# Kernel tuning notes

Hardware: AMD Instinct MI355X
Metric: run time of the kernel (lower is better)

The kernel has to match this reference:

```python
import math
import jax, jax.numpy as jnp
from jax import lax

D_MODEL = 1024
BATCH = 8
SEQ = 2048
DEPTH = 2

GRID_W = 64
CTX_LEN = 256
N_MIXERS = 2
N_HYENA = (DEPTH + 1) // 2
N_RGLRU = DEPTH // 2
D_FF = 2816
N_MOD = 9
MACARON = 0.5
NORM_EPS = 1e-6
POS_BASE = 10000.0
HY_WIDTH = D_MODEL
HY_SHORT = 3
HY_EMB = 33
HY_BANDS = (HY_EMB - 1) // 2
HY_FILTER_HIDDEN = 64
HY_FAST_DECAY = 0.3
HY_SLOW_DECAY = 1.5
HY_DECAY_TARGET = 1e-2
RG_WIDTH = D_MODEL
RG_HEADS = 4
RG_BLOCK = RG_WIDTH // RG_HEADS
RG_CONV = 4
RG_C = 8.0


F32 = jnp.float32


def rmsnorm(x, g):
    xf = x.astype(F32)
    y = xf * lax.rsqrt(jnp.mean(xf * xf, axis=-1, keepdims=True) + NORM_EPS)
    return (y * g.astype(F32)).astype(x.dtype)


def modulate(x, shift, scale):
    return x * (1 + scale) + shift


def dwconv(u, w, b):
    K = w.shape[0]
    L = u.shape[1]
    lo = (K - 1) // 2
    hi = K - 1 - lo
    up = jnp.pad(u, ((0, 0), (lo, hi), (0, 0)))
    out = b
    for k in range(K):
        out = out + up[:, k:k + L] * w[k]
    return out


def grid_pos_embed(L):
    rows = L // GRID_W
    row = jnp.repeat(jnp.arange(rows, dtype=F32), GRID_W)
    col = jnp.tile(jnp.arange(GRID_W, dtype=F32), rows)
    quarter = D_MODEL // 4
    omega = POS_BASE ** (-jnp.arange(quarter, dtype=F32) / quarter)
    def emb(p):
        ang = p[:, None] * omega[None]
        return jnp.concatenate([jnp.sin(ang), jnp.cos(ang)], axis=-1)
    return jnp.concatenate([emb(row), emb(col)], axis=-1)


def ffn_sublayer(x, shift, scale, gate, g_pre, g_post, w1, w3, w2):
    h = modulate(rmsnorm(x, g_pre), shift, scale)
    y = (jax.nn.silu(h @ w1) * (h @ w3)) @ w2
    return x + MACARON * gate * rmsnorm(y, g_post)


def hyena_filters(L, fw0, fb0, fw1, fb1, fw2, fb2, freq, fwout):
    t = jnp.linspace(0.0, 1.0, L, dtype=F32)[:, None]
    w = 2.0 * math.pi * jnp.arange(L, dtype=F32)[:, None] / L
    f = jnp.linspace(1e-4, HY_BANDS - 1, HY_BANDS, dtype=F32)[None]
    phase = f * w
    z = jnp.concatenate([t, jnp.cos(phase), -jnp.sin(phase)], axis=-1)
    hdn = jnp.sin(freq[0] * (z @ fw0 + fb0))
    hdn = jnp.sin(freq[1] * (hdn @ fw1 + fb1))
    hdn = jnp.sin(freq[2] * (hdn @ fw2 + fb2))
    filt = (hdn @ fwout).astype(F32)
    max_decay = math.log(HY_DECAY_TARGET) / HY_FAST_DECAY
    min_decay = math.log(HY_DECAY_TARGET) / HY_SLOW_DECAY
    deltas = jnp.abs(jnp.linspace(min_decay, max_decay, HY_WIDTH, dtype=F32))
    decay = jnp.exp(-t * deltas[None])
    return filt[:, :HY_WIDTH] * decay, filt[:, HY_WIDTH:] * decay


def bidir_long_conv(u, h_fwd, h_bwd, bias):
    L = u.shape[1]
    filt_circ = jnp.concatenate([h_fwd, jnp.zeros_like(h_fwd[:1]), h_bwd[:0:-1]], axis=0)
    k_f = jnp.fft.rfft(filt_circ, n=2 * L, axis=0)
    uf = u.astype(F32)
    u_f = jnp.fft.rfft(uf, n=2 * L, axis=1)
    y = jnp.fft.irfft(u_f * k_f[None], n=2 * L, axis=1)[:, :L]
    return (y + uf * bias.astype(F32)).astype(u.dtype)


def hyena_mixer(h, w_in, b_in, conv_w, conv_b, fw0, fb0, fw1, fb1, fw2, fb2, freq, fwout,
                filt_bias, w_out, b_out):
    L = h.shape[1]
    u = dwconv(h @ w_in + b_in, conv_w, conv_b)
    x0, x1, v = jnp.split(u, 3, axis=-1)
    h_fwd, h_bwd = hyena_filters(L, fw0, fb0, fw1, fb1, fw2, fb2, freq, fwout)
    y = x0 * bidir_long_conv(x1 * v, h_fwd, h_bwd, filt_bias)
    return y @ w_out + b_out


def rglru_coeffs(xc, wa, ba, wi, bi, lam):
    B, L, R = xc.shape
    xh = xc.reshape(B, L, RG_HEADS, RG_BLOCK)
    r = jax.nn.sigmoid((jnp.einsum('blhi,hij->blhj', xh, wa).reshape(B, L, R) + ba).astype(F32))
    i = jax.nn.sigmoid((jnp.einsum('blhi,hij->blhj', xh, wi).reshape(B, L, R) + bi).astype(F32))
    log_a = -RG_C * r * jax.nn.softplus(-lam.astype(F32))
    a = jnp.exp(log_a)
    b = jnp.sqrt(-jnp.expm1(2.0 * log_a)) * i * xc.astype(F32)
    return a, b


def linear_scan(a, b, h0, reverse):
    if h0 is not None:
        first = -1 if reverse else 0
        b = b.at[:, first].add(a[:, first] * h0)
    def combine(left, right):
        a_l, b_l = left
        a_r, b_r = right
        return a_r * a_l, a_r * b_l + b_r
    _, hs = lax.associative_scan(combine, (a, b), axis=1, reverse=reverse)
    return hs


def rglru_mixer(h_c, h_l, ctx_out, w_in, b_in, conv_w, conv_b, wa, ba, wi, bi, lam, w_out, b_out):
    def project(h):
        u = h @ w_in + b_in
        gate_br, rec_br = jnp.split(u, 2, axis=-1)
        return gate_br, dwconv(rec_br, conv_w, conv_b)
    g_c, xc_c = project(h_c)
    g_l, xc_l = project(h_l)
    y_l = 0.0
    y_c = 0.0
    for d, rev in enumerate((False, True)):
        a_c, b_c = rglru_coeffs(xc_c, wa[d], ba[d], wi[d], bi[d], lam[d])
        hs_c = linear_scan(a_c, b_c, None, rev)
        h_end = hs_c[:, 0] if rev else hs_c[:, -1]
        a_l, b_l = rglru_coeffs(xc_l, wa[d], ba[d], wi[d], bi[d], lam[d])
        y_l = y_l + linear_scan(a_l, b_l, h_end, rev)
        if ctx_out:
            y_c = y_c + hs_c
    out_l = ((y_l * jax.nn.gelu(g_l)) @ w_out + b_out).astype(h_l.dtype)
    out_c = ((y_c * jax.nn.gelu(g_c)) @ w_out + b_out).astype(h_c.dtype) if ctx_out else None
    return out_l, out_c


def setup_inputs(seed: int = 0) -> dict:
    key = jax.random.key(seed)
    ks = iter(jax.random.split(key, 64))
    def nrm(shape, scale):
        return jax.random.normal(next(ks), shape, F32) * scale
    D, F, R = D_MODEL, D_FF, RG_WIDTH
    H3 = 3 * HY_WIDTH
    FO = HY_FILTER_HIDDEN
    a_init = jax.random.uniform(next(ks), (N_RGLRU, 2, R), F32, 0.9, 0.999) ** (1.0 / RG_C)
    return {
        "x": nrm((BATCH, SEQ, D), 1.0),
        "c": nrm((BATCH, D), 1.0),
        "ctx": nrm((BATCH, CTX_LEN, D), 1.0),
        "c_ctx": nrm((D,), 1.0),
        "ada_w": nrm((DEPTH, D, N_MOD * D), D ** -0.5),
        "ada_b": nrm((DEPTH, N_MOD * D), 0.01),
        "norm_g": 1.0 + nrm((DEPTH, 6, D), 0.05),
        "ffn_w1": nrm((DEPTH, 2, D, F), D ** -0.5),
        "ffn_w3": nrm((DEPTH, 2, D, F), D ** -0.5),
        "ffn_w2": nrm((DEPTH, 2, F, D), F ** -0.5),
        "hy_w_in": nrm((N_HYENA, D, H3), D ** -0.5),
        "hy_b_in": nrm((N_HYENA, H3), 0.01),
        "hy_conv_w": nrm((N_HYENA, HY_SHORT, H3), HY_SHORT ** -0.5),
        "hy_conv_b": nrm((N_HYENA, H3), 0.01),
        "hy_fw0": nrm((N_HYENA, HY_EMB, FO), HY_EMB ** -0.5),
        "hy_fb0": nrm((N_HYENA, FO), 0.1),
        "hy_fw1": nrm((N_HYENA, FO, FO), FO ** -0.5),
        "hy_fb1": nrm((N_HYENA, FO), 0.1),
        "hy_fw2": nrm((N_HYENA, FO, FO), FO ** -0.5),
        "hy_fb2": nrm((N_HYENA, FO), 0.1),
        "hy_freq": 1.0 + nrm((N_HYENA, 3, FO), 0.05),
        "hy_fwout": nrm((N_HYENA, FO, 2 * HY_WIDTH), FO ** -0.5),
        "hy_filt_bias": nrm((N_HYENA, HY_WIDTH), 1.0),
        "hy_w_out": nrm((N_HYENA, HY_WIDTH, D), HY_WIDTH ** -0.5),
        "hy_b_out": nrm((N_HYENA, D), 0.01),
        "rg_w_in": nrm((N_RGLRU, D, 2 * R), D ** -0.5),
        "rg_b_in": nrm((N_RGLRU, 2 * R), 0.01),
        "rg_conv_w": nrm((N_RGLRU, RG_CONV, R), RG_CONV ** -0.5),
        "rg_conv_b": nrm((N_RGLRU, R), 0.01),
        "rg_wa": nrm((N_RGLRU, 2, RG_HEADS, RG_BLOCK, RG_BLOCK), RG_BLOCK ** -0.5),
        "rg_ba": nrm((N_RGLRU, 2, R), 0.01),
        "rg_wi": nrm((N_RGLRU, 2, RG_HEADS, RG_BLOCK, RG_BLOCK), RG_BLOCK ** -0.5),
        "rg_bi": nrm((N_RGLRU, 2, R), 0.01),
        "rg_lam": jnp.log(a_init) - jnp.log1p(-a_init),
        "rg_w_out": nrm((N_RGLRU, R, D), R ** -0.5),
        "rg_b_out": nrm((N_RGLRU, D), 0.01),
    }


def reference(x, c, ctx, c_ctx, ada_w, ada_b, norm_g, ffn_w1, ffn_w3, ffn_w2,
              hy_w_in, hy_b_in, hy_conv_w, hy_conv_b, hy_fw0, hy_fb0, hy_fw1, hy_fb1,
              hy_fw2, hy_fb2, hy_freq, hy_fwout, hy_filt_bias, hy_w_out, hy_b_out,
              rg_w_in, rg_b_in, rg_conv_w, rg_conv_b, rg_wa, rg_ba, rg_wi, rg_bi, rg_lam,
              rg_w_out, rg_b_out):
    L = x.shape[1]
    x = x + grid_pos_embed(L).astype(x.dtype)[None]
    s = ctx
    for i in range(DEPTH):
        kind = i % N_MIXERS
        j = i // N_MIXERS
        last = i == DEPTH - 1
        ctx_out = not last
        ctx_in = ctx_out or kind == 1
        g = norm_g[i]
        mod_l = jnp.split((jax.nn.silu(c) @ ada_w[i] + ada_b[i])[:, None, :], N_MOD, axis=-1)
        x = ffn_sublayer(x, mod_l[0], mod_l[1], mod_l[2], g[0], g[1],
                         ffn_w1[i, 0], ffn_w3[i, 0], ffn_w2[i, 0])
        if ctx_in:
            mod_c = jnp.split(jax.nn.silu(c_ctx) @ ada_w[i] + ada_b[i], N_MOD, axis=-1)
            s = ffn_sublayer(s, mod_c[0], mod_c[1], mod_c[2], g[0], g[1],
                             ffn_w1[i, 0], ffn_w3[i, 0], ffn_w2[i, 0])
            h_c = modulate(rmsnorm(s, g[2]), mod_c[3], mod_c[4])
        h_l = modulate(rmsnorm(x, g[2]), mod_l[3], mod_l[4])
        if kind == 0:
            hp = (hy_w_in[j], hy_b_in[j], hy_conv_w[j], hy_conv_b[j], hy_fw0[j], hy_fb0[j],
                  hy_fw1[j], hy_fb1[j], hy_fw2[j], hy_fb2[j], hy_freq[j], hy_fwout[j],
                  hy_filt_bias[j], hy_w_out[j], hy_b_out[j])
            y_l = hyena_mixer(h_l, *hp)
            y_c = hyena_mixer(h_c, *hp) if ctx_out else None
        else:
            y_l, y_c = rglru_mixer(h_c, h_l, ctx_out, rg_w_in[j], rg_b_in[j], rg_conv_w[j],
                                   rg_conv_b[j], rg_wa[j], rg_ba[j], rg_wi[j], rg_bi[j],
                                   rg_lam[j], rg_w_out[j], rg_b_out[j])
        x = x + mod_l[5] * rmsnorm(y_l, g[3])
        x = ffn_sublayer(x, mod_l[6], mod_l[7], mod_l[8], g[4], g[5],
                         ffn_w1[i, 1], ffn_w3[i, 1], ffn_w2[i, 1])
        if ctx_out:
            s = s + mod_c[5] * rmsnorm(y_c, g[3])
            s = ffn_sublayer(s, mod_c[6], mod_c[7], mod_c[8], g[4], g[5],
                             ffn_w1[i, 1], ffn_w3[i, 1], ffn_w2[i, 1])
    return x
```

## Files before the change

### kernel.hip

```cpp
#include <hip/hip_runtime.h>
#include <hip/hip_cooperative_groups.h>
#include <cstdio>
#include <cstdint>
namespace cg = cooperative_groups;

#define LAS __attribute__((address_space(3)))
typedef unsigned short bf16_t;
typedef short bf16x8 __attribute__((ext_vector_type(8)));
typedef float f32x4 __attribute__((ext_vector_type(4)));
typedef float f32x2 __attribute__((ext_vector_type(2)));
typedef unsigned u32x4 __attribute__((ext_vector_type(4)));
typedef unsigned u32x2 __attribute__((ext_vector_type(2)));

constexpr int T_ALL = 18432, T_LAT = 16384, DM = 1024, FF = 2816, SEQ = 2048, CTXL = 256, NB = 8;
constexpr int LDS_MAIN = 131072;
constexpr int LDS_BYTES = LDS_MAIN + 16;
constexpr int NPHASE = 26;
#define REPEAT_MASK 0u
constexpr size_t OFF_XS = 0;
constexpr size_t OFF_Y = OFF_XS + 8388608;
constexpr size_t OFF_H = OFF_Y + 37748736;
constexpr size_t OFF_BIG = OFF_H + 37748736;
constexpr size_t OFF_W = OFF_BIG + 113246208;
constexpr size_t OFF_MOD = OFF_W + 42991616;
// ... 163 lines not shown
                u32x4 w; w.x = cvt_pk_bf16(v[0], v[1]); w.y = cvt_pk_bf16(v[2], v[3]); w.z = cvt_pk_bf16(v[4], v[5]); w.w = cvt_pk_bf16(v[6], v[7]);
                *(u32x4*)rowp = w;
            }
    }
};
struct EpiBf16 {
    static constexpr bool PERM = true;
    bf16_t* O; int ldc; const float* cbias; const float* rbias; int split_cols; size_t split_stride; bf16_t* P;
    __device__ __forceinline__ void operator()(const f32x4 (&acc)[2][2][4][2], const Unit& u, int wr, int wc, int fr, int fq) const {
        const int row0 = u.pm * BM + wr * 64 + fr; int colt = u.pn * BM; bf16_t* base = O;
        const bool part = u.ks > 0;
        if (part) base = P + (size_t)(u.ks - 1) * (2048 * DM) - (size_t)T_LAT * ldc;
        if (split_cols) { const int t = colt / split_cols; base += (size_t)t * split_stride; colt -= t * split_cols; }
        const int col0 = colt + wc * 32 + 8 * fq, bcol0 = u.pn * BM + wc * 32 + 8 * fq;
        f32x4 bv[2][2];
#pragma unroll
        for (int bj = 0; bj < 2; ++bj)
#pragma unroll
            for (int n = 0; n < 2; ++n) bv[bj][n] = (cbias && !part) ? *(const f32x4*)(cbias + bcol0 + bj * HALF + 4 * n) : (f32x4){0.f, 0.f, 0.f, 0.f};
#pragma unroll
        for (int ai = 0; ai < 2; ++ai)
#pragma unroll
            for (int m = 0; m < 4; ++m) {
                const int row = row0 + ai * HALF + m * 16;
                const float rb = rbias ? rbias[row] : 0.f;
                bf16_t* rowp = base + (size_t)row * ldc + col0;
#pragma unroll
                for (int bj = 0; bj < 2; ++bj) { f32x4 v0 = acc[ai][bj][m][0] + bv[bj][0] + rb, v1 = acc[ai][bj][m][1] + bv[bj][1] + rb;
                    u32x4 w; w.x = cvt_pk_bf16(v0[0], v0[1]); w.y = cvt_pk_bf16(v0[2], v0[3]); w.z = cvt_pk_bf16(v1[0], v1[1]); w.w = cvt_pk_bf16(v1[2], v1[3]);
                    *(u32x4*)(rowp + bj * HALF) = w; }
            }
    }
};
struct EpiGate {
    static constexpr bool PERM = false;
    unsigned* GA0; unsigned* GA1; const bf16_t* XC; const float* ba; const float* bi; const float* lam;
    __device__ __forceinline__ void operator()(const f32x4 (&acc)[2][2][4][2], const Unit& u, int wr, int wc, int fr, int fq) const {
        const int row0 = u.pm * BM + wr * 64 + fr;
        const int ch0 = (u.pn >> 2) * 256 + (u.pn & 3) * 64 + wc * 16 + fq * 4;
#pragma unroll
        for (int d = 0; d < 2; ++d) {
            unsigned* GA = d ? GA1 : GA0;
#pragma unroll
            for (int ai = 0; ai < 2; ++ai)
#pragma unroll
                for (int m = 0; m < 4; ++m) {
                    const int row = row0 + ai * HALF + m * 16;
                    const f32x4 bav = *(const f32x4*)(ba + d * DM + ch0), biv = *(const f32x4*)(bi + d * DM + ch0), spv = *(const f32x4*)(lam + d * DM + ch0);
                    const u32x2 xr = *(const u32x2*)(XC + (size_t)row * DM + ch0);
                    const float xc[4] = {bf2f(xr.x & 0xffffu), bf2f(xr.x >> 16), bf2f(xr.y & 0xffffu), bf2f(xr.y >> 16)};
                    u32x4 w;
#pragma unroll
                    for (int j = 0; j < 4; ++j) {
                        const float rr = sigmoidf_(acc[ai][d][m][0][j] + bav[j]);
                        const float ii = sigmoidf_(acc[ai][d][m][1][j] + biv[j]);
                        const float la = rr * spv[j];
                        const float bb = sqrtf(fmaxf(1.0f - __expf(2.0f * la), 0.f)) * ii * xc[j];
                        w[j] = cvt_pk_bf16(la, bb);
                    }
                    *(u32x4*)(GA + (size_t)row * DM + ch0) = w;
                    asm volatile("" ::: "memory");
                }
        }
    }
};
}

__device__ __forceinline__ void convT_tile(LAS unsigned char* lds, const float* src, int N, int K, bf16_t* dst, int mode, int aux, int tile) {
    LAS float* t = (LAS float*)lds;
    const int ntn = N / 256, tk = tile / ntn, tn = tile % ntn, k0 = tk * 64, n0 = tn * 256, tid = threadIdx.x;
    {
        const int kk = tid >> 6, n4 = (tid & 63) * 4;
        f32x4 v[8];
#pragma unroll
        for (int i = 0; i < 8; ++i) v[i] = *(const f32x4*)(src + (size_t)(k0 + kk + 8 * i) * N + n0 + n4);
#pragma unroll
        for (int i = 0; i < 8; ++i)
#pragma unroll
            for (int j = 0; j < 4; ++j) t[(kk + 8 * i) * 257 + n4 + j] = v[i][j];
    }
    __syncthreads();
#pragma unroll
    for (int i = 0; i < 4; ++i) {
        const int pi = tid + 512 * i, n = pi >> 3, k8 = (pi & 7) * 8, ng = n0 + n;
        int row;
        if (mode == 0) row = ng;
        else if (mode == 1) row = (ng >> 7) * 256 + (ng & 127);
        else if (mode == 2) row = (ng >> 7) * 256 + 128 + (ng & 127);
        else { const int d = aux & 1, gate = (aux >> 1) & 1, h = aux >> 2; const int pn = 4 * h + (ng >> 6), q = ng & 63;
               row = 256 * pn + 128 * d + 32 * (q >> 4) + 16 * gate + (q & 15); }
        float v[8];
#pragma unroll
        for (int j = 0; j < 8; ++j) v[j] = t[(k8 + j) * 257 + n];
        u32x4 w; w.x = pack2(v[0], v[1]); w.y = pack2(v[2], v[3]); w.z = pack2(v[4], v[5]); w.w = pack2(v[6], v[7]);
        *(u32x4*)(dst + (size_t)row * K + k0 + k8) = w;
// ... 132 lines not shown
#pragma unroll 1
        for (int e0 = 0; e0 < 64; e0 += 32) {
            float wv[32];
#pragma unroll
            for (int e = 0; e < 32; ++e) wv[e] = fwout[(e0 + e) * 2048 + n];
#pragma unroll
            for (int e = 0; e < 32; ++e)
#pragma unroll
                for (int i = 0; i < 16; ++i) acc[i] += hA[i * 64 + e0 + e] * wv[e];
        }
        const int c = n & 1023; const bool bwd = n >= 1024;
        const float delta = fabsf(min_decay + (float)c * ((max_decay - min_decay) / 1023.0f));
        bf16_t* dst = FT + (size_t)c * ldq;
#pragma unroll
        for (int i = 0; i < 16; ++i) {
            const int k = k0 + i;
            const float tk = (float)k / (float)(L - 1);
            const float val = acc[i] * __expf(-tk * delta);
            if (!bwd) dst[(L - 1) - k] = (bf16_t)f2bf(val);
            else if (k >= 1) dst[(L - 1) + k] = (bf16_t)f2bf(val);
        }
        if (k0 == 0 && !bwd) dst[2 * L - 1] = 0;
    }
    __syncthreads();
}
__device__ __forceinline__ void filter_phase(PARG p, LAS unsigned char* lds) {
    for (int item = (int)gridDim.x - 1 - (int)blockIdx.x; item < 144; item += gridDim.x) {
        if (item < 128) filter_item(p, lds, SEQ, item * 16, (bf16_t*)(p.ws + OFF_FILT), 4096);
        else filter_item(p, lds, CTXL, (item - 128) * 16, (bf16_t*)(p.ws + OFF_FILTC), 512);
    }
}

struct EwArgs { int init; int has_h; int nrows; float coef; int lres, gate_i, gpost_i; int lh, gpre_i, shift_i, scale_i; int nks; };
__device__ __forceinline__ float* xrow_ptr(PARG p, int row) { return row < T_LAT ? p.out + (size_t)row * DM : (float*)(p.ws + OFF_XS) + (size_t)(row - T_LAT) * DM; }
__device__ __forceinline__ void ew_phase(PARG p, const EwArgs a) {
    const int lane = threadIdx.x & 63, wv = threadIdx.x >> 6;
    const float* MOD = (const float*)(p.ws + OFF_MOD);
    const float* NG = p.in[6];
    const bf16_t* Y = (const bf16_t*)(p.ws + OFF_Y);
    bf16_t* H = (bf16_t*)(p.ws + OFF_H);
    for (int row = blockIdx.x * 8 + wv; row < a.nrows; row += gridDim.x * 8) {
        const int midx = row < T_LAT ? (row >> 11) : 8;
        float* xp = xrow_ptr(p, row);
        f32x4 x[4], g[4], sh[4], scl[4];
        if (a.has_h) {
#pragma unroll
            for (int q = 0; q < 4; ++q) {
                const int col = q * 256 + lane * 4;
                g[q] = *(const f32x4*)(NG + ((size_t)a.lh * 6 + a.gpre_i) * DM + col);
                sh[q] = *(const f32x4*)(MOD + ((size_t)a.lh * 9 + midx) * 9216 + a.shift_i * DM + col);
                scl[q] = *(const f32x4*)(MOD + ((size_t)a.lh * 9 + midx) * 9216 + a.scale_i * DM + col);
            }
        }
        if (a.init) {
            if (row < T_LAT) {
                const int t = row & (SEQ - 1); const float pr = (float)(t >> 6), pc = (float)(t & 63);
#pragma unroll
                for (int q = 0; q < 4; ++q) {
                    const int col = q * 256 + lane * 4;
                    f32x4 v = *(const f32x4*)(p.in[0] + (size_t)row * DM + col);
#pragma unroll
                    for (int j = 0; j < 4; ++j) {
                        const int d = col + j, i = d & 255;
                        const float om = __expf(-(float)i * (9.210340371976184f / 256.0f));
                        const float ang = ((d < 512) ? pr : pc) * om;
                        v[j] += ((d >> 8) & 1) ? cosf(ang) : sinf(ang);
                    }
                    x[q] = v;
                }
            } else {
#pragma unroll
                for (int q = 0; q < 4; ++q) x[q] = *(const f32x4*)(p.in[2] + (size_t)(row - T_LAT) * DM + q * 256 + lane * 4);
            }
        } else {
            f32x4 y[4], gt[4], gp[4]; u32x2 yr[4]; float ss = 0.f;
#pragma unroll
            for (int q = 0; q < 4; ++q) {
                const int col = q * 256 + lane * 4;
                x[q] = *(const f32x4*)(xp + col);
                yr[q] = *(const u32x2*)(Y + (size_t)row * DM + col);
                gt[q] = *(const f32x4*)(MOD + ((size_t)a.lres * 9 + midx) * 9216 + a.gate_i * DM + col);
                gp[q] = *(const f32x4*)(NG + ((size_t)a.lres * 6 + a.gpost_i) * DM + col);
            }
#pragma unroll
            for (int q = 0; q < 4; ++q) {
                y[q] = (f32x4){bf2f(yr[q].x & 0xffffu), bf2f(yr[q].x >> 16), bf2f(yr[q].y & 0xffffu), bf2f(yr[q].y >> 16)};
                if (row >= T_LAT) for (int k = 0; k + 1 < a.nks; ++k) {
                    const u32x2 pr2 = *(const u32x2*)((const bf16_t*)(p.ws + OFF_YP) + ((size_t)k * 2048 + (row - T_LAT)) * DM + q * 256 + lane * 4);
                    y[q] = y[q] + (f32x4){bf2f(pr2.x & 0xffffu), bf2f(pr2.x >> 16), bf2f(pr2.y & 0xffffu), bf2f(pr2.y >> 16)};
                }
#pragma unroll
                for (int j = 0; j < 4; ++j) ss += y[q][j] * y[q][j];
            }
            ss = wave_sum(ss);
            const float r = a.coef * rsqrtf(ss * (1.0f / DM) + 1e-6f);
#pragma unroll
            for (int q = 0; q < 4; ++q) x[q] = x[q] + (r * gt[q]) * (y[q] * gp[q]);
        }
#pragma unroll
        for (int q = 0; q < 4; ++q) *(f32x4*)(xp + q * 256 + lane * 4) = x[q];
        if (a.has_h) {
            float ss = 0.f;
#pragma unroll
            for (int q = 0; q < 4; ++q)
#pragma unroll
                for (int j = 0; j < 4; ++j) ss += x[q][j] * x[q][j];
            ss = wave_sum(ss);
            const float r = rsqrtf(ss * (1.0f / DM) + 1e-6f);
#pragma unroll
            for (int q = 0; q < 4; ++q) {
                const int col = q * 256 + lane * 4;
                const f32x4 h = (x[q] * r) * g[q] * (scl[q] + 1.0f) + sh[q];
                u32x2 w; w.x = pack2(h[0], h[1]); w.y = pack2(h[2], h[3]);
                *(u32x2*)(H + (size_t)row * DM + col) = w;
            }
        }
    }
}

template <int L>
__device__ __forceinline__ void longconv_channel(PARG p, LAS unsigned char* lds, int c) {
    constexpr int NBLK = L / 64, NCOL = NBLK * 8, FLEN = 2 * L, CSTRIDE = FLEN * 2 + 32, ZSTRIDE = 144;
    constexpr int Z_OFF = 8 * CSTRIDE;
    constexpr int MB = (L == SEQ) ? 4 : 1, CBW = (L == SEQ) ? 2 : 1;
    static_assert(Z_OFF + NCOL * ZSTRIDE <= LDS_MAIN, "lds");
    const int tid = threadIdx.x, wid = tid >> 6, lane = tid & 63, fr = lane & 15, fq = lane >> 4;
    const int tok0 = (L == SEQ) ? 0 : T_LAT;
    const bf16_t* UT = (const bf16_t*)(p.ws + OFF_BIG);
    const bf16_t* FT = (L == SEQ) ? (const bf16_t*)(p.ws + OFF_FILT) + (size_t)c * 4096 : (const bf16_t*)(p.ws + OFF_FILTC) + (size_t)c * 512;
    bf16_t* YT = (bf16_t*)(p.ws + OFF_Y);
    const float* cw = p.in[12]; const float* cb = p.in[13];
    for (int v = tid; v < FLEN / 8; v += 512) *(LAS u32x4*)(lds + v * 16) = *(const u32x4*)(FT + v * 8);
    {
// ... 94 lines not shown
        }
    }
    }
    {
        const float w00 = cw[0 * 3072 + c], w01 = cw[1 * 3072 + c], w02 = cw[2 * 3072 + c], b0 = cb[c], fbias = p.in[22][c];
        const bf16_t* r0 = UT + (size_t)c * T_ALL + tok0;
#pragma unroll
        for (int x = 0; x < CBW; ++x)
#pragma unroll
            for (int m = 0; m < MB; ++m) {
                const int col = 16 * (cb0 + x) + fr, i = col >> 3, b = col & 7, r = 16 * (mb0 + m) + 4 * fq, t = 64 * i + r;
                const size_t o = (size_t)b * L + t;
                const u32x2 xr = *(const u32x2*)(r0 + o);
                float xv[6];
                xv[0] = t > 0 ? bf2f(r0[o - 1]) : 0.f; xv[5] = t + 4 < L ? bf2f(r0[o + 4]) : 0.f;
                xv[1] = bf2f(xr.x & 0xffffu); xv[2] = bf2f(xr.x >> 16); xv[3] = bf2f(xr.y & 0xffffu); xv[4] = bf2f(xr.y >> 16);
                const u32x2 zr = *(const LAS u32x2*)(lds + Z_OFF + col * ZSTRIDE + r * 2);
                const float zv[4] = {bf2f(zr.x & 0xffffu), bf2f(zr.x >> 16), bf2f(zr.y & 0xffffu), bf2f(zr.y >> 16)};
                float o4[4];
#pragma unroll
                for (int j = 0; j < 4; ++j) o4[j] = (b0 + w00 * xv[j] + w01 * xv[j + 1] + w02 * xv[j + 2]) * (acc[x][m][j] + fbias * zv[j]);
                u32x2 w; w.x = pack2(o4[0], o4[1]); w.y = pack2(o4[2], o4[3]);
                *(u32x2*)(YT + (size_t)c * T_ALL + tok0 + o) = w;
            }
    }
    __syncthreads();
}
__device__ __forceinline__ void longconv_phase(PARG p, LAS unsigned char* lds) {
    for (int c = blockIdx.x; c < DM; c += gridDim.x) longconv_channel<SEQ>(p, lds, c);
    for (int c = blockIdx.x; c < DM; c += gridDim.x) longconv_channel<CTXL>(p, lds, c);
}

__device__ __forceinline__ void transpose_phase(PARG p, LAS unsigned char* lds) {
    const bf16_t* S = (const bf16_t*)(p.ws + OFF_Y); bf16_t* Dst = (bf16_t*)(p.ws + OFF_H);
    LAS bf16_t* t = (LAS bf16_t*)lds;
    const int tid = threadIdx.x;
    for (int item = blockIdx.x; item < 16 * (T_ALL / 64); item += gridDim.x) {
        const int c0 = (item & 15) * 64, t0 = (item >> 4) * 64;
        { const int c = tid >> 3, t8 = (tid & 7) * 8;
          *(LAS u32x4*)(t + c * 72 + t8) = *(const u32x4*)(S + (size_t)(c0 + c) * T_ALL + t0 + t8); }
        __syncthreads();
        { const int tt = tid >> 3, c8 = (tid & 7) * 8;
          unsigned v[8];
#pragma unroll
          for (int j = 0; j < 8; ++j) v[j] = t[(c8 + j) * 72 + tt];
          u32x4 w; w.x = v[0] | (v[1] << 16); w.y = v[2] | (v[3] << 16); w.z = v[4] | (v[5] << 16); w.w = v[6] | (v[7] << 16);
          *(u32x4*)(Dst + (size_t)(t0 + tt) * DM + c0 + c8) = w; }
        __syncthreads();
    }
}

__device__ __forceinline__ void rgconv_phase(PARG p) {
    const bf16_t* R = (const bf16_t*)(p.ws + OFF_BIG + 37748736); bf16_t* XC = (bf16_t*)(p.ws + OFF_H);
    const float* cw = p.in[27]; const float* cb = p.in[28];
    for (int it = blockIdx.x * 512 + threadIdx.x; it < T_ALL * 128; it += gridDim.x * 512) {
        const int row = it >> 7, c8 = (it & 127) * 8;
        int t, L;
        if (row < T_LAT) { t = row & (SEQ - 1); L = SEQ; } else { t = (row - T_LAT) & (CTXL - 1); L = CTXL; }
        float o[8];
#pragma unroll
        for (int j = 0; j < 8; ++j) o[j] = cb[c8 + j];
#pragma unroll
        for (int k = 0; k < 4; ++k) {
            const int tt = t + k - 1;
            if (tt >= 0 && tt < L) {
                const u32x4 v = *(const u32x4*)(R + (size_t)(row + k - 1) * DM + c8);
                const f32x4 w0 = *(const f32x4*)(cw + k * DM + c8), w1 = *(const f32x4*)(cw + k * DM + c8 + 4);
#pragma unroll
                for (int j = 0; j < 4; ++j) { const float lo = bf2f(v[j] & 0xffffu), hi = bf2f(v[j] >> 16);
                    o[2 * j] += lo * (j < 2 ? w0[2 * j] : w1[2 * j - 4]); o[2 * j + 1] += hi * (j < 2 ? w0[2 * j + 1] : w1[2 * j - 3]); }
            }
        }
        u32x4 w; w.x = pack2(o[0], o[1]); w.y = pack2(o[2], o[3]); w.z = pack2(o[4], o[5]); w.w = pack2(o[6], o[7]);
        *(u32x4*)(XC + (size_t)row * DM + c8) = w;
    }
}

__device__ __forceinline__ int scan_row(int dir, int b, int q) {
    if (q < CTXL) return T_LAT + b * CTXL + (dir ? (CTXL - 1 - q) : q);
    const int t = q - CTXL; return b * SEQ + (dir ? (SEQ - 1 - t) : t);
}
__device__ __forceinline__ void scan_agg_phase(PARG p) {
    const unsigned* GA0 = (const unsigned*)(p.ws + OFF_BIG + 37748736); const unsigned* GA1 = (const unsigned*)(p.ws + OFF_EXTRA);
    f32x2* AGG = (f32x2*)(p.ws + OFF_Y);
    const int lane = threadIdx.x & 63, wv = threadIdx.x >> 6;
    for (int item = blockIdx.x * 8 + wv; item < 2 * 8 * 36 * 16; item += gridDim.x * 8) {
        const int cg_ = item & 15, k = (item >> 4) % 36, b = ((item >> 4) / 36) & 7, dir = (item >> 4) / 288;
        const int ch = cg_ * 64 + lane;
        const unsigned* GA = dir ? GA1 : GA0;
        const int r0 = scan_row(dir, b, 64 * k); const int step = dir ? -1 : 1;
        float A = 1.f, Bv = 0.f;
#pragma unroll 16
        for (int s = 0; s < 64; ++s) {
            const unsigned v = GA[(size_t)(r0 + step * s) * DM + ch];
            const float a = __expf(bf2f(v & 0xffffu)), bb = bf2f(v >> 16);
            A *= a; Bv = a * Bv + bb;
        }
        AGG[(((size_t)dir * 8 + b) * 36 + k) * DM + ch] = (f32x2){A, Bv};
    }
}
__device__ __forceinline__ void scan_out_phase(PARG p) {
    const unsigned* GA0 = (const unsigned*)(p.ws + OFF_BIG + 37748736); const unsigned* GA1 = (const unsigned*)(p.ws + OFF_EXTRA);
    const f32x2* AGG = (const f32x2*)(p.ws + OFF_Y);
    const bf16_t* G = (const bf16_t*)(p.ws + OFF_BIG);
    bf16_t* H = (bf16_t*)(p.ws + OFF_H);
    const int lane = threadIdx.x & 63, wv = threadIdx.x >> 6;
    for (int item = blockIdx.x * 8 + wv; item < 8 * 32 * 16; item += gridDim.x * 8) {
        const int cg_ = item & 15, kl = (item >> 4) & 31, b = item >> 9;
        const int ch = cg_ * 64 + lane;
        float hf = 0.f, hr = 0.f;
        { const f32x2* ag = AGG + ((size_t)0 * 8 + b) * 36 * DM + ch; const int n = 4 + kl;
          for (int k = 0; k < n; ++k) { const f32x2 v = ag[(size_t)k * DM]; hf = v.x * hf + v.y; } }
        { const f32x2* ag = AGG + ((size_t)1 * 8 + b) * 36 * DM + ch; const int n = 4 + (31 - kl);
          for (int k = 0; k < n; ++k) { const f32x2 v = ag[(size_t)k * DM]; hr = v.x * hr + v.y; } }
        const int row0 = b * SEQ + kl * 64;
        float hs[64];
#pragma unroll
        for (int s = 0; s < 64; ++s) {
            const unsigned v = GA0[(size_t)(row0 + s) * DM + ch];
            hf = __expf(bf2f(v & 0xffffu)) * hf + bf2f(v >> 16); hs[s] = hf;
        }
#pragma unroll
        for (int s = 63; s >= 0; --s) {
            const unsigned v = GA1[(size_t)(row0 + s) * DM + ch];
            hr = __expf(bf2f(v & 0xffffu)) * hr + bf2f(v >> 16);
            const float g = bf2f(G[(size_t)(row0 + s) * DM + ch]);
            H[(size_t)(row0 + s) * DM + ch] = (bf16_t)f2bf((hs[s] + hr) * geluf_(g));
        }
    }
}


#define XB_TMO      128
#define XB_XCNT(j)  (256  + 64 * (j))
#define XB_XSUB(j)  (1280 + 64 * (j))
#define XB_XGEN(j)  (2304 + 64 * (j))
#define XB_TOP      3328
#define XB_TOPGEN   3392
#define XCD_BAR_WORDS 3456
#define XB_SPIN_CAP (1u << 18)
__device__ __forceinline__ unsigned xb_ld(unsigned* p)              { return __hip_atomic_load(p, __ATOMIC_RELAXED, __HIP_MEMORY_SCOPE_AGENT); }
__device__ __forceinline__ unsigned xb_add(unsigned* p, unsigned v) { return __hip_atomic_fetch_add(p, v, __ATOMIC_RELAXED, __HIP_MEMORY_SCOPE_AGENT); }
__device__ __forceinline__ unsigned xb_xcc_id() { return (unsigned)__builtin_amdgcn_s_getreg((3 << 11) | 20) & 0xFu; }
#define XB_SPIN(cond, bar) do { unsigned _sp = 0; while (cond) { __builtin_amdgcn_s_sleep(1); \
    if ((++_sp & 255u) == 0u) { if (xb_ld(&(bar)[XB_TMO])) break; if (_sp > XB_SPIN_CAP) { atomicAdd(&(bar)[XB_TMO], 1u); break; } } } } while (0)
struct XcdBarrier { unsigned* bar; unsigned x; volatile LAS unsigned* st; };
__device__ __forceinline__ XcdBarrier xcd_barrier_post(unsigned* bar, volatile LAS unsigned* st) {
// ... 15 lines not shown
    nloc = mine > 0u ? mine : 1u; nx = cnt > 0u ? cnt : 1u;
}
__device__ __forceinline__ void xcd_barrier(const XcdBarrier& b) {
    asm volatile("s_waitcnt vmcnt(0)" ::: "memory");
    __syncthreads();
    if (threadIdx.x == 0) {
        unsigned* bar = b.bar;
        __builtin_amdgcn_s_waitcnt(0);
        unsigned nloc = b.st[0], nx = b.st[1];
        if (nloc == 0u) { xcd_barrier_complete(bar, b.x, nloc, nx); b.st[0] = nloc; b.st[1] = nx; }
        const unsigned old = xb_add(&bar[XB_XSUB(b.x)], 1u);
        const unsigned gen = old / nloc;
        if (old + 1u == (gen + 1u) * nloc) {
            __builtin_amdgcn_fence(__ATOMIC_RELEASE, "agent");
            asm volatile("s_waitcnt vmcnt(0)" ::: "memory");
            const unsigned og = xb_add(&bar[XB_TOP], 1u);
            const unsigned tg = og / nx;
            if (og + 1u == (tg + 1u) * nx) xb_add(&bar[XB_TOPGEN], 1u);
            else XB_SPIN(xb_ld(&bar[XB_TOPGEN]) == tg, bar);
            __builtin_amdgcn_fence(__ATOMIC_ACQUIRE, "agent");
            xb_add(&bar[XB_XGEN(b.x)], 1u);
            asm volatile("s_waitcnt vmcnt(0)" ::: "memory");
        } else {
            XB_SPIN(xb_ld(&bar[XB_XGEN(b.x)]) == gen, bar);
            __builtin_amdgcn_fence(__ATOMIC_ACQUIRE, "agent");
            asm volatile("s_waitcnt vmcnt(0)" ::: "memory");
        }
    }
    __syncthreads();
}

__device__ __forceinline__ void run_gemm1(PARG p, LAS unsigned char* lds, int s, int M) {
    const bf16_t* W = (const bf16_t*)(p.ws + OFF_W);
    pg8::Gemm g{(const bf16_t*)(p.ws + OFF_H), W + (s ? W_13_1 : W_13_0), M, 2 * FF, DM, DM, DM, 1 << 20, 0};
    pg8::StaticOrder S; S.init(T_LAT, g.N, g.K, gridDim.x, blockIdx.x, (M - T_LAT) / 256, 1);
    pg8::EpiSwiglu E{(bf16_t*)(p.ws + OFF_BIG)};
    pg8::gemm_phase(lds, g, S, E);
}
__device__ __forceinline__ void run_gemm2(PARG p, LAS unsigned char* lds, int s, int M) {
    const bf16_t* W = (const bf16_t*)(p.ws + OFF_W);
    pg8::Gemm g{(const bf16_t*)(p.ws + OFF_BIG), W + (s ? W_2_1 : W_2_0), M, DM, FF, FF, FF, 1 << 20, 0};
    pg8::StaticOrder S; S.init(T_LAT, g.N, g.K, gridDim.x, blockIdx.x, (M - T_LAT) / 256, 2);
    pg8::EpiBf16 E{(bf16_t*)(p.ws + OFF_Y), DM, nullptr, nullptr, 0, 0, (bf16_t*)(p.ws + OFF_YP)};
    pg8::gemm_phase(lds, g, S, E);
}

#ifndef PHSEL
#define PHSEL -1
#endif
__device__ __forceinline__ void run_phase(PARG p, LAS unsigned char* lds, int ph) {
    const bf16_t* W = (const bf16_t*)(p.ws + OFF_W);
    switch (ph) {
    case 0: if (PHSEL >= 0 && PHSEL != 0) break; ada_phase(p, lds); filter_phase(p, lds); convert_weights(p, lds, 0); break;
    case 1: if (PHSEL >= 0 && PHSEL != 1) break; ew_phase(p, EwArgs{1, 1, T_ALL, 0.f, 0, 0, 0, 0, 0, 0, 1, 1}); break;
    case 2: if (PHSEL >= 0 && PHSEL != 2) break; run_gemm1(p, lds, 0, T_ALL); break;
    case 3: if (PHSEL >= 0 && PHSEL != 3) break; run_gemm2(p, lds, 0, T_ALL); break;
    case 4: if (PHSEL >= 0 && PHSEL != 4) break; ew_phase(p, EwArgs{0, 1, T_ALL, 0.5f, 0, 2, 1, 0, 2, 3, 4, 2}); break;
    case 5: if (PHSEL >= 0 && PHSEL != 5) break; {
        pg8::Gemm g{W + W_HYIN, (const bf16_t*)(p.ws + OFF_H), 3 * DM, T_ALL, DM, DM, DM, 1 << 20, 0};
        pg8::StaticOrder S; S.init(g.M, g.N, g.K, gridDim.x, blockIdx.x, 0, 1);
        pg8::EpiBf16 E{(bf16_t*)(p.ws + OFF_BIG), T_ALL, nullptr, p.in[11], 0, 0, nullptr};
        pg8::gemm_phase(lds, g, S, E);
    } break;
    case 6: if (PHSEL >= 0 && PHSEL != 6) break; longconv_phase(p, lds); break;
    case 7: if (PHSEL >= 0 && PHSEL != 7) break; transpose_phase(p, lds); break;
    case 8: if (PHSEL >= 0 && PHSEL != 8) break; {
        pg8::Gemm g{(const bf16_t*)(p.ws + OFF_H), W + W_HYOUT, T_ALL, DM, DM, DM, DM, 1 << 20, 0};
        pg8::StaticOrder S; S.init(T_LAT, g.N, g.K, gridDim.x, blockIdx.x, 8, 4);
        pg8::EpiBf16 E{(bf16_t*)(p.ws + OFF_Y), DM, p.in[24], nullptr, 0, 0, (bf16_t*)(p.ws + OFF_YP)};
        pg8::gemm_phase(lds, g, S, E);
    } break;
    case 9: if (PHSEL >= 0 && PHSEL != 9) break; ew_phase(p, EwArgs{0, 1, T_ALL, 1.0f, 0, 5, 3, 0, 4, 6, 7, 4}); break;
    case 10: if (PHSEL >= 0 && PHSEL != 10) break; run_gemm1(p, lds, 1, T_ALL); break;
    case 11: if (PHSEL >= 0 && PHSEL != 11) break; run_gemm2(p, lds, 1, T_ALL); break;
    case 12: if (PHSEL >= 0 && PHSEL != 12) break; ew_phase(p, EwArgs{0, 1, T_ALL, 0.5f, 0, 8, 5, 1, 0, 0, 1, 2}); convert_weights(p, lds, 1);
        if (blockIdx.x == gridDim.x - 1) for (int i = threadIdx.x; i < 2 * DM; i += 512) ((float*)(p.ws + OFF_SP8))[i] = -8.0f * log1pf(__expf(-p.in[33][i]));
        break;
    case 13: if (PHSEL >= 0 && PHSEL != 13) break; run_gemm1(p, lds, 0, T_ALL); break;
    case 14: if (PHSEL >= 0 && PHSEL != 14) break; run_gemm2(p, lds, 0, T_ALL); break;
    case 15: if (PHSEL >= 0 && PHSEL != 15) break; ew_phase(p, EwArgs{0, 1, T_ALL, 0.5f, 1, 2, 1, 1, 2, 3, 4, 2}); break;
    case 16: if (PHSEL >= 0 && PHSEL != 16) break; {
        pg8::Gemm g{(const bf16_t*)(p.ws + OFF_H), W + W_RGIN, T_ALL, 2 * DM, DM, DM, DM, 1 << 20, 0};
        pg8::StaticOrder S; S.init(T_LAT, g.N, g.K, gridDim.x, blockIdx.x, 8, 1);
        pg8::EpiBf16 E{(bf16_t*)(p.ws + OFF_BIG), DM, p.in[26], nullptr, DM, (size_t)T_ALL * DM, nullptr};
        pg8::gemm_phase(lds, g, S, E);
    } break;
    case 17: if (PHSEL >= 0 && PHSEL != 17) break; rgconv_phase(p); break;
    case 18: if (PHSEL >= 0 && PHSEL != 18) break; {
        pg8::Gemm g{(const bf16_t*)(p.ws + OFF_H), W + W_GATE, T_ALL, 4096, 256, DM, 256, 4, 256};
        pg8::StaticOrder S; S.init(T_LAT, g.N, g.K, gridDim.x, blockIdx.x, 8, 1);
        pg8::EpiGate E{(unsigned*)(p.ws + OFF_BIG + 37748736), (unsigned*)(p.ws + OFF_EXTRA), (const bf16_t*)(p.ws + OFF_H), p.in[30], p.in[32], (const float*)(p.ws + OFF_SP8)};
        pg8::gemm_phase(lds, g, S, E);
    } break;
    case 19: if (PHSEL >= 0 && PHSEL != 19) break; scan_agg_phase(p); break;
    case 20: if (PHSEL >= 0 && PHSEL != 20) break; scan_out_phase(p); break;
    case 21: if (PHSEL >= 0 && PHSEL != 21) break; {
        pg8::Gemm g{(const bf16_t*)(p.ws + OFF_H), W + W_RGOUT, T_LAT, DM, DM, DM, DM, 1 << 20, 0};
        pg8::StaticOrder S; S.init(T_LAT, g.N, g.K, gridDim.x, blockIdx.x, 0, 1);
        pg8::EpiBf16 E{(bf16_t*)(p.ws + OFF_Y), DM, p.in[35], nullptr, 0, 0, nullptr};
        pg8::gemm_phase(lds, g, S, E);
    } break;
    case 22: if (PHSEL >= 0 && PHSEL != 22) break; ew_phase(p, EwArgs{0, 1, T_LAT, 1.0f, 1, 5, 3, 1, 4, 6, 7, 1}); break;
    case 23: if (PHSEL >= 0 && PHSEL != 23) break; run_gemm1(p, lds, 1, T_LAT); break;
    case 24: if (PHSEL >= 0 && PHSEL != 24) break; run_gemm2(p, lds, 1, T_LAT); break;
    case 25: if (PHSEL >= 0 && PHSEL != 25) break; ew_phase(p, EwArgs{0, 0, T_LAT, 0.5f, 1, 8, 5, 0, 0, 0, 0, 1}); break;
    default: break;
    }
}

__global__ void __launch_bounds__(512, 2) mega_kernel(Params p) {
    extern __shared__ __attribute__((aligned(16))) unsigned char shm[];
    LAS unsigned char* lds = (LAS unsigned char*)shm;
    cg::grid_group grid = cg::this_grid();
    typedef const __attribute__((address_space(4))) Params* KP;
    const KP kp = (KP)__builtin_amdgcn_kernarg_segment_ptr();
    volatile LAS unsigned* st = (volatile LAS unsigned*)(lds + LDS_MAIN);
    if (threadIdx.x == 0) { st[0] = 0u; st[1] = 0u; }
    __syncthreads();
    XcdBarrier xb; xb.bar = nullptr; xb.x = 0; xb.st = st;
    if (kp->ph_hi - kp->ph_lo > 1) xb = xcd_barrier_post((unsigned*)(kp->ws + OFF_BAR), st);
    if (kp->ph_hi > 4096) grid.sync();
#define PH(k) { KP q = kp; asm volatile("" : "+s"(q)); const int lo_ = q->ph_lo, hi_ = q->ph_hi; if (lo_ <= (k) && (k) < hi_) { run_phase(*q, lds, (k)); if ((REPEAT_MASK >> (k)) & 1u) { xcd_barrier(xb); run_phase(*q, lds, (k)); } if ((k) + 1 < hi_) xcd_barrier(xb); } }
    PH(0) PH(1) PH(2) PH(3) PH(4) PH(5) PH(6) PH(7) PH(8) PH(9) PH(10) PH(11) PH(12) PH(13) PH(14) PH(15) PH(16) PH(17) PH(18) PH(19) PH(20) PH(21) PH(22) PH(23) PH(24) PH(25)
#undef PH
}

#ifndef N_LAUNCH_MODE
#define N_LAUNCH_MODE 0
#endif

extern "C" void kernel_launch(void* const* d_in, const int* in_sizes, int n_in, void* d_out, int out_size, void* d_ws, size_t ws_size, hipStream_t stream) {
    static int grid = 0;
    if (grid == 0) {
        if (n_in != 36 || ws_size < WS_END) { fprintf(stderr, "kernel_launch: unexpected n_in %d / ws_size %zu (need %zu)\n", n_in, ws_size, (size_t)WS_END); grid = -1; return; }
        int dev = 0, cus = 0, per_cu = 0;
        hipGetDevice(&dev);
        hipDeviceGetAttribute(&cus, hipDeviceAttributeMultiprocessorCount, dev);
        if (hipFuncSetAttribute((const void*)mega_kernel, hipFuncAttributeMaxDynamicSharedMemorySize, LDS_BYTES) != hipSuccess) { fprintf(stderr, "hipFuncSetAttribute failed\n"); grid = -1; return; }
        if (hipOccupancyMaxActiveBlocksPerMultiprocessor(&per_cu, (const void*)mega_kernel, 512, LDS_BYTES) != hipSuccess || per_cu < 1) { fprintf(stderr, "occupancy query: %d\n", per_cu); per_cu = 1; }
        (void)hipGetLastError();
        grid = cus * 1;
    }
    if (grid < 0) return;
    Params p{};
    for (int i = 0; i < 36; ++i) p.in[i] = (const float*)d_in[i];
    p.out = (float*)d_out; p.ws = (unsigned char*)d_ws;
#if N_LAUNCH_MODE == 1
    for (int ph = 0; ph < NPHASE; ++ph) {
        p.ph_lo = ph; p.ph_hi = ph + 1;
        hipLaunchKernelGGL(mega_kernel, dim3(grid), dim3(512), LDS_BYTES, stream, p);
    }
#else
    p.ph_lo = 0; p.ph_hi = NPHASE;
    if (hipMemsetAsync((unsigned char*)d_ws + OFF_BAR, 0, XCD_BAR_WORDS * 4, stream) != hipSuccess) { fprintf(stderr, "memset failed\n"); return; }
    void* args[] = {&p};
    hipError_t e = hipLaunchCooperativeKernel((const void*)mega_kernel, dim3(grid), dim3(512), args, LDS_BYTES, stream);
// ... 4 lines not shown
```

Measured before the change: 2.482 ms.

## Fuse RG-LRU chunk aggregation into gate GEMM epilogue and store residual in bf16

```diff
diff --git a/kernel.hip b/kernel.hip
--- a/kernel.hip
+++ b/kernel.hip
@@ -219,19 +219,45 @@
             }
     }
 };
+__device__ __forceinline__ float dpp_shr(float oldv, float v, int sh) {
+    int r;
+    switch (sh) {
+    case 1: r = __builtin_amdgcn_update_dpp(__float_as_int(oldv), __float_as_int(v), 0x111, 0xf, 0xf, false); break;
+    case 2: r = __builtin_amdgcn_update_dpp(__float_as_int(oldv), __float_as_int(v), 0x112, 0xf, 0xf, false); break;
+    case 4: r = __builtin_amdgcn_update_dpp(__float_as_int(oldv), __float_as_int(v), 0x114, 0xf, 0xf, false); break;
+    default: r = __builtin_amdgcn_update_dpp(__float_as_int(oldv), __float_as_int(v), 0x118, 0xf, 0xf, false); break;
+    }
+    return __int_as_float(r);
+}
+__device__ __forceinline__ float dpp_shl(float oldv, float v, int sh) {
+    int r;
+    switch (sh) {
+    case 1: r = __builtin_amdgcn_update_dpp(__float_as_int(oldv), __float_as_int(v), 0x101, 0xf, 0xf, false); break;
+    case 2: r = __builtin_amdgcn_update_dpp(__float_as_int(oldv), __float_as_int(v), 0x102, 0xf, 0xf, false); break;
+    case 4: r = __builtin_amdgcn_update_dpp(__float_as_int(oldv), __float_as_int(v), 0x104, 0xf, 0xf, false); break;
+    default: r = __builtin_amdgcn_update_dpp(__float_as_int(oldv), __float_as_int(v), 0x108, 0xf, 0xf, false); break;
+    }
+    return __int_as_float(r);
+}
 struct EpiGate {
     static constexpr bool PERM = false;
-    unsigned* GA0; unsigned* GA1; const bf16_t* XC; const float* ba; const float* bi; const float* lam;
+    unsigned* GA0; unsigned* GA1; const bf16_t* XC; const float* ba; const float* bi; const float* lam; f32x2* AGG;
     __device__ __forceinline__ void operator()(const f32x4 (&acc)[2][2][4][2], const Unit& u, int wr, int wc, int fr, int fq) const {
         const int row0 = u.pm * BM + wr * 64 + fr;
         const int ch0 = (u.pn >> 2) * 256 + (u.pn & 3) * 64 + wc * 16 + fq * 4;
+        const bool isctx = u.pm >= 64;
+        const int bseq = isctx ? (u.pm - 64) : (u.pm >> 3);
 #pragma unroll
         for (int d = 0; d < 2; ++d) {
             unsigned* GA = d ? GA1 : GA0;
 #pragma unroll
-            for (int ai = 0; ai < 2; ++ai)
-#pragma unroll
-                for (int m = 0; m < 4; ++m) {
+            for (int ai = 0; ai < 2; ++ai) {
+                float Aq[4], Bq[4];
+#pragma unroll
+                for (int j = 0; j < 4; ++j) { Aq[j] = 1.f; Bq[j] = 0.f; }
+#pragma unroll
+                for (int m0 = 0; m0 < 4; ++m0) {
+                    const int m = d ? 3 - m0 : m0;
                     const int row = row0 + ai * HALF + m * 16;
                     const f32x4 bav = *(const f32x4*)(ba + d * DM + ch0), biv = *(const f32x4*)(bi + d * DM + ch0), spv = *(const f32x4*)(lam + d * DM + ch0);
                     const u32x2 xr = *(const u32x2*)(XC + (size_t)row * DM + ch0);
@@ -246,8 +272,29 @@
                         w[j] = cvt_pk_bf16(la, bb);
                     }
                     *(u32x4*)(GA + (size_t)row * DM + ch0) = w;
+#pragma unroll
+                    for (int j = 0; j < 4; ++j) {
+                        float a = __expf(bf2f(w[j] & 0xffffu)), b = bf2f(w[j] >> 16);
+#pragma unroll
+                        for (int sh = 1; sh < 16; sh <<= 1) {
+                            const float ap = d ? dpp_shl(1.f, a, sh) : dpp_shr(1.f, a, sh);
+                            const float bp = d ? dpp_shl(0.f, b, sh) : dpp_shr(0.f, b, sh);
+                            b = a * bp + b; a = a * ap;
+                        }
+                        Bq[j] = a * Bq[j] + b; Aq[j] = a * Aq[j];
+                    }
                     asm volatile("" ::: "memory");
                 }
+                if (fr == (d ? 0 : 15)) {
+                    const int c64 = 2 * ai + wr;
+                    int k;
+                    if (isctx) k = d ? 3 - c64 : c64;
+                    else { const int kl = (u.pm & 7) * 4 + c64; k = 4 + (d ? 31 - kl : kl); }
+                    f32x2* dst = AGG + (((size_t)d * 8 + bseq) * 36 + k) * DM + ch0;
+                    *(f32x4*)dst = (f32x4){Aq[0], Bq[0], Aq[1], Bq[1]};
+                    *(f32x4*)(dst + 2) = (f32x4){Aq[2], Bq[2], Aq[3], Bq[3]};
+                }
+            }
         }
     }
 };
@@ -446,16 +493,15 @@
 }
 
 struct EwArgs { int init; int has_h; int nrows; float coef; int lres, gate_i, gpost_i; int lh, gpre_i, shift_i, scale_i; int nks; };
-__device__ __forceinline__ float* xrow_ptr(PARG p, int row) { return row < T_LAT ? p.out + (size_t)row * DM : (float*)(p.ws + OFF_XS) + (size_t)(row - T_LAT) * DM; }
 __device__ __forceinline__ void ew_phase(PARG p, const EwArgs a) {
     const int lane = threadIdx.x & 63, wv = threadIdx.x >> 6;
     const float* MOD = (const float*)(p.ws + OFF_MOD);
     const float* NG = p.in[6];
     const bf16_t* Y = (const bf16_t*)(p.ws + OFF_Y);
-    bf16_t* H = (bf16_t*)(p.ws + OFF_H);
+    bf16_t* H = (bf16_t*)(p.out);
     for (int row = blockIdx.x * 8 + wv; row < a.nrows; row += gridDim.x * 8) {
         const int midx = row < T_LAT ? (row >> 11) : 8;
-        float* xp = xrow_ptr(p, row);
+        bf16_t* xp = (bf16_t*)(p.ws + OFF_H) + (size_t)row * DM;
         f32x4 x[4], g[4], sh[4], scl[4];
         if (a.has_h) {
 #pragma unroll
@@ -491,7 +537,7 @@
 #pragma unroll
             for (int q = 0; q < 4; ++q) {
                 const int col = q * 256 + lane * 4;
-                x[q] = *(const f32x4*)(xp + col);
+                { const u32x2 xv = *(const u32x2*)(xp + col); x[q] = (f32x4){bf2f(xv.x & 0xffffu), bf2f(xv.x >> 16), bf2f(xv.y & 0xffffu), bf2f(xv.y >> 16)}; }
                 yr[q] = *(const u32x2*)(Y + (size_t)row * DM + col);
                 gt[q] = *(const f32x4*)(MOD + ((size_t)a.lres * 9 + midx) * 9216 + a.gate_i * DM + col);
                 gp[q] = *(const f32x4*)(NG + ((size_t)a.lres * 6 + a.gpost_i) * DM + col);
@@ -511,8 +557,13 @@
 #pragma unroll
             for (int q = 0; q < 4; ++q) x[q] = x[q] + (r * gt[q]) * (y[q] * gp[q]);
         }
-#pragma unroll
-        for (int q = 0; q < 4; ++q) *(f32x4*)(xp + q * 256 + lane * 4) = x[q];
+        if (!a.has_h) {
+#pragma unroll
+            for (int q = 0; q < 4; ++q) *(f32x4*)(p.out + (size_t)row * DM + q * 256 + lane * 4) = x[q];
+        } else {
+#pragma unroll
+            for (int q = 0; q < 4; ++q) { u32x2 w; w.x = pack2(x[q][0], x[q][1]); w.y = pack2(x[q][2], x[q][3]); *(u32x2*)(xp + q * 256 + lane * 4) = w; }
+        }
         if (a.has_h) {
             float ss = 0.f;
 #pragma unroll
@@ -673,7 +724,7 @@
 }
 
 __device__ __forceinline__ void transpose_phase(PARG p, LAS unsigned char* lds) {
-    const bf16_t* S = (const bf16_t*)(p.ws + OFF_Y); bf16_t* Dst = (bf16_t*)(p.ws + OFF_H);
+    const bf16_t* S = (const bf16_t*)(p.ws + OFF_Y); bf16_t* Dst = (bf16_t*)(p.out);
     LAS bf16_t* t = (LAS bf16_t*)lds;
     const int tid = threadIdx.x;
     for (int item = blockIdx.x; item < 16 * (T_ALL / 64); item += gridDim.x) {
@@ -692,7 +743,7 @@
 }
 
 __device__ __forceinline__ void rgconv_phase(PARG p) {
-    const bf16_t* R = (const bf16_t*)(p.ws + OFF_BIG + 37748736); bf16_t* XC = (bf16_t*)(p.ws + OFF_H);
+    const bf16_t* R = (const bf16_t*)(p.ws + OFF_BIG + 37748736); bf16_t* XC = (bf16_t*)(p.out);
     const float* cw = p.in[27]; const float* cb = p.in[28];
     for (int it = blockIdx.x * 512 + threadIdx.x; it < T_ALL * 128; it += gridDim.x * 512) {
         const int row = it >> 7, c8 = (it & 127) * 8;
@@ -744,16 +795,25 @@
     const unsigned* GA0 = (const unsigned*)(p.ws + OFF_BIG + 37748736); const unsigned* GA1 = (const unsigned*)(p.ws + OFF_EXTRA);
     const f32x2* AGG = (const f32x2*)(p.ws + OFF_Y);
     const bf16_t* G = (const bf16_t*)(p.ws + OFF_BIG);
-    bf16_t* H = (bf16_t*)(p.ws + OFF_H);
+    bf16_t* H = (bf16_t*)(p.out);
     const int lane = threadIdx.x & 63, wv = threadIdx.x >> 6;
     for (int item = blockIdx.x * 8 + wv; item < 8 * 32 * 16; item += gridDim.x * 8) {
         const int cg_ = item & 15, kl = (item >> 4) & 31, b = item >> 9;
         const int ch = cg_ * 64 + lane;
         float hf = 0.f, hr = 0.f;
-        { const f32x2* ag = AGG + ((size_t)0 * 8 + b) * 36 * DM + ch; const int n = 4 + kl;
-          for (int k = 0; k < n; ++k) { const f32x2 v = ag[(size_t)k * DM]; hf = v.x * hf + v.y; } }
-        { const f32x2* ag = AGG + ((size_t)1 * 8 + b) * 36 * DM + ch; const int n = 4 + (31 - kl);
-          for (int k = 0; k < n; ++k) { const f32x2 v = ag[(size_t)k * DM]; hr = v.x * hr + v.y; } }
+        {
+            const f32x2* ag0 = AGG + ((size_t)0 * 8 + b) * 36 * DM + ch; const int n0 = 4 + kl;
+            const f32x2* ag1 = AGG + ((size_t)1 * 8 + b) * 36 * DM + ch; const int n1 = 4 + (31 - kl);
+#pragma unroll 1
+            for (int k0 = 0; k0 < 36; k0 += 12) {
+                f32x2 v0[12], v1[12];
+#pragma unroll
+                for (int k = 0; k < 12; ++k) { v0[k] = (k0 + k < n0) ? ag0[(size_t)(k0 + k) * DM] : (f32x2){1.f, 0.f}; v1[k] = (k0 + k < n1) ? ag1[(size_t)(k0 + k) * DM] : (f32x2){1.f, 0.f}; }
+#pragma unroll
+                for (int k = 0; k < 12; ++k) { hf = v0[k].x * hf + v0[k].y; hr = v1[k].x * hr + v1[k].y; }
+            }
+            asm volatile("" ::: "memory");
+        }
         const int row0 = b * SEQ + kl * 64;
         float hs[64];
 #pragma unroll
@@ -835,7 +895,7 @@
 
 __device__ __forceinline__ void run_gemm1(PARG p, LAS unsigned char* lds, int s, int M) {
     const bf16_t* W = (const bf16_t*)(p.ws + OFF_W);
-    pg8::Gemm g{(const bf16_t*)(p.ws + OFF_H), W + (s ? W_13_1 : W_13_0), M, 2 * FF, DM, DM, DM, 1 << 20, 0};
+    pg8::Gemm g{(const bf16_t*)(p.out), W + (s ? W_13_1 : W_13_0), M, 2 * FF, DM, DM, DM, 1 << 20, 0};
     pg8::StaticOrder S; S.init(T_LAT, g.N, g.K, gridDim.x, blockIdx.x, (M - T_LAT) / 256, 1);
     pg8::EpiSwiglu E{(bf16_t*)(p.ws + OFF_BIG)};
     pg8::gemm_phase(lds, g, S, E);
@@ -860,7 +920,7 @@
     case 3: if (PHSEL >= 0 && PHSEL != 3) break; run_gemm2(p, lds, 0, T_ALL); break;
     case 4: if (PHSEL >= 0 && PHSEL != 4) break; ew_phase(p, EwArgs{0, 1, T_ALL, 0.5f, 0, 2, 1, 0, 2, 3, 4, 2}); break;
     case 5: if (PHSEL >= 0 && PHSEL != 5) break; {
-        pg8::Gemm g{W + W_HYIN, (const bf16_t*)(p.ws + OFF_H), 3 * DM, T_ALL, DM, DM, DM, 1 << 20, 0};
+        pg8::Gemm g{W + W_HYIN, (const bf16_t*)(p.out), 3 * DM, T_ALL, DM, DM, DM, 1 << 20, 0};
         pg8::StaticOrder S; S.init(g.M, g.N, g.K, gridDim.x, blockIdx.x, 0, 1);
         pg8::EpiBf16 E{(bf16_t*)(p.ws + OFF_BIG), T_ALL, nullptr, p.in[11], 0, 0, nullptr};
         pg8::gemm_phase(lds, g, S, E);
@@ -868,7 +928,7 @@
     case 6: if (PHSEL >= 0 && PHSEL != 6) break; longconv_phase(p, lds); break;
     case 7: if (PHSEL >= 0 && PHSEL != 7) break; transpose_phase(p, lds); break;
     case 8: if (PHSEL >= 0 && PHSEL != 8) break; {
-        pg8::Gemm g{(const bf16_t*)(p.ws + OFF_H), W + W_HYOUT, T_ALL, DM, DM, DM, DM, 1 << 20, 0};
+        pg8::Gemm g{(const bf16_t*)(p.out), W + W_HYOUT, T_ALL, DM, DM, DM, DM, 1 << 20, 0};
         pg8::StaticOrder S; S.init(T_LAT, g.N, g.K, gridDim.x, blockIdx.x, 8, 4);
         pg8::EpiBf16 E{(bf16_t*)(p.ws + OFF_Y), DM, p.in[24], nullptr, 0, 0, (bf16_t*)(p.ws + OFF_YP)};
         pg8::gemm_phase(lds, g, S, E);
@@ -883,22 +943,22 @@
     case 14: if (PHSEL >= 0 && PHSEL != 14) break; run_gemm2(p, lds, 0, T_ALL); break;
     case 15: if (PHSEL >= 0 && PHSEL != 15) break; ew_phase(p, EwArgs{0, 1, T_ALL, 0.5f, 1, 2, 1, 1, 2, 3, 4, 2}); break;
     case 16: if (PHSEL >= 0 && PHSEL != 16) break; {
-        pg8::Gemm g{(const bf16_t*)(p.ws + OFF_H), W + W_RGIN, T_ALL, 2 * DM, DM, DM, DM, 1 << 20, 0};
+        pg8::Gemm g{(const bf16_t*)(p.out), W + W_RGIN, T_ALL, 2 * DM, DM, DM, DM, 1 << 20, 0};
         pg8::StaticOrder S; S.init(T_LAT, g.N, g.K, gridDim.x, blockIdx.x, 8, 1);
         pg8::EpiBf16 E{(bf16_t*)(p.ws + OFF_BIG), DM, p.in[26], nullptr, DM, (size_t)T_ALL * DM, nullptr};
         pg8::gemm_phase(lds, g, S, E);
     } break;
     case 17: if (PHSEL >= 0 && PHSEL != 17) break; rgconv_phase(p); break;
     case 18: if (PHSEL >= 0 && PHSEL != 18) break; {
-        pg8::Gemm g{(const bf16_t*)(p.ws + OFF_H), W + W_GATE, T_ALL, 4096, 256, DM, 256, 4, 256};
+        pg8::Gemm g{(const bf16_t*)(p.out), W + W_GATE, T_ALL, 4096, 256, DM, 256, 4, 256};
         pg8::StaticOrder S; S.init(T_LAT, g.N, g.K, gridDim.x, blockIdx.x, 8, 1);
-        pg8::EpiGate E{(unsigned*)(p.ws + OFF_BIG + 37748736), (unsigned*)(p.ws + OFF_EXTRA), (const bf16_t*)(p.ws + OFF_H), p.in[30], p.in[32], (const float*)(p.ws + OFF_SP8)};
+        pg8::EpiGate E{(unsigned*)(p.ws + OFF_BIG + 37748736), (unsigned*)(p.ws + OFF_EXTRA), (const bf16_t*)(p.out), p.in[30], p.in[32], (const float*)(p.ws + OFF_SP8), (f32x2*)(p.ws + OFF_Y)};
         pg8::gemm_phase(lds, g, S, E);
     } break;
-    case 19: if (PHSEL >= 0 && PHSEL != 19) break; scan_agg_phase(p); break;
+    case 19: break;
     case 20: if (PHSEL >= 0 && PHSEL != 20) break; scan_out_phase(p); break;
     case 21: if (PHSEL >= 0 && PHSEL != 21) break; {
-        pg8::Gemm g{(const bf16_t*)(p.ws + OFF_H), W + W_RGOUT, T_LAT, DM, DM, DM, DM, 1 << 20, 0};
+        pg8::Gemm g{(const bf16_t*)(p.out), W + W_RGOUT, T_LAT, DM, DM, DM, DM, 1 << 20, 0};
         pg8::StaticOrder S; S.init(T_LAT, g.N, g.K, gridDim.x, blockIdx.x, 0, 1);
         pg8::EpiBf16 E{(bf16_t*)(p.ws + OFF_Y), DM, p.in[35], nullptr, 0, 0, nullptr};
         pg8::gemm_phase(lds, g, S, E);
@@ -924,7 +984,7 @@
     if (kp->ph_hi - kp->ph_lo > 1) xb = xcd_barrier_post((unsigned*)(kp->ws + OFF_BAR), st);
     if (kp->ph_hi > 4096) grid.sync();
 #define PH(k) { KP q = kp; asm volatile("" : "+s"(q)); const int lo_ = q->ph_lo, hi_ = q->ph_hi; if (lo_ <= (k) && (k) < hi_) { run_phase(*q, lds, (k)); if ((REPEAT_MASK >> (k)) & 1u) { xcd_barrier(xb); run_phase(*q, lds, (k)); } if ((k) + 1 < hi_) xcd_barrier(xb); } }
-    PH(0) PH(1) PH(2) PH(3) PH(4) PH(5) PH(6) PH(7) PH(8) PH(9) PH(10) PH(11) PH(12) PH(13) PH(14) PH(15) PH(16) PH(17) PH(18) PH(19) PH(20) PH(21) PH(22) PH(23) PH(24) PH(25)
+    PH(0) PH(1) PH(2) PH(3) PH(4) PH(5) PH(6) PH(7) PH(8) PH(9) PH(10) PH(11) PH(12) PH(13) PH(14) PH(15) PH(16) PH(17) PH(18) PH(20) PH(21) PH(22) PH(23) PH(24) PH(25)
 #undef PH
 }
 
```

After: 2.375 ms. 1.05x faster.
